# Kernel optimization log

Measured on AMD Instinct MI355X. Metric: run time of the kernel, lower is better.

The kernel has to match this reference:

```python
"""Four post-norm (DeepNorm) layers of a chunk-causal hybrid streaming encoder trunk.

Each layer: x -> LN(alpha*x + W_o[ sig(g_a)*up_a(HGRN2(x)) + sig(g_b)*up_b(S5(x)) ])
            x -> LN(alpha*x + PEER(x))
Input  x: (BATCH, SEQ, D_MODEL) float32.
Output  : (BATCH, SEQ, D_MODEL).
"""
import math
import jax, jax.numpy as jnp
from jax import lax
import numpy as np

D_MODEL = 2048
BATCH = 1
SEQ = 8192
DEPTH = 4

CHUNK = 64
A_HEADS = 8
A_KDIM = 128
A_VDIM = 128
A_KWIDTH = A_HEADS * A_KDIM
A_VWIDTH = A_HEADS * A_VDIM
B_GROUPS = 64
B_GROUP_CH = 16
B_STATE = 64
B_WIDTH = B_GROUPS * B_GROUP_CH
S5_DT_MIN = 1e-3
S5_DT_MAX = 1e-1
S5_EIG_CLIP = -1e-4
IN_SIZES = (A_KWIDTH, A_KWIDTH, A_VWIDTH, A_VWIDTH, B_WIDTH, D_MODEL, D_MODEL)
IN_COLS = sum(IN_SIZES)
IN_SPLITS = tuple(int(v) for v in np.cumsum(IN_SIZES)[:-1])
P_HEADS = 8
P_QDIM = 256
P_HALF = P_QDIM // 2
P_NKEYS = 128
P_NEXP = P_NKEYS * P_NKEYS
P_TOPK = 16
P_BLOCK = 128
ALPHA = (2.0 * DEPTH) ** 0.25
BETA = (8.0 * DEPTH) ** -0.25
LN_EPS = 1e-5
RMS_EPS = 1e-6


def layer_norm(x, g, b):
    xf = x.astype(jnp.float32)
    mu = jnp.mean(xf, axis=-1, keepdims=True)
    var = jnp.mean(jnp.square(xf - mu), axis=-1, keepdims=True)
    y = (xf - mu) * lax.rsqrt(var + LN_EPS) * g.astype(jnp.float32) + b.astype(jnp.float32)
    return y.astype(x.dtype)


def hgrn2_lower_bounds(lb_logits):
    p = jax.nn.softmax(lb_logits.astype(jnp.float32), axis=0)
    c = jnp.cumsum(p, axis=0)
    return c - c[0:1]


def hgrn2_mixer(q, fz, i, g, lb, norm_g):
    bsz, L, _ = q.shape
    nc = L // CHUNK
    f32 = jnp.float32
    q = q.astype(f32); fz = fz.astype(f32); i = i.astype(f32)
    logf = jnp.logaddexp(jnp.log(lb), jnp.log1p(-lb) + jax.nn.log_sigmoid(fz))
    k = -jnp.expm1(logf)

    def to_chunks(t, d):
        return jnp.moveaxis(t.reshape(bsz, nc, CHUNK, A_HEADS, d), 1, 0)

    qc = to_chunks(q, A_KDIM)
    kc = to_chunks(k, A_KDIM)
    vc = to_chunks(i, A_VDIM)
    bc = jnp.cumsum(to_chunks(logf, A_KDIM), axis=2)
    mask = jnp.tril(jnp.ones((CHUNK, CHUNK), dtype=bool))[None, :, :, None, None]

    def step(S, inp):
        qq, kk, vv, bb = inp
        b_last = bb[:, -1]
        o_inter = jnp.einsum('bthd,bhdv->bthv', qq * jnp.exp(bb), S)
        diff = bb[:, :, None] - bb[:, None, :]
        decay = jnp.exp(jnp.where(mask, diff, -jnp.inf))
        att = jnp.sum(qq[:, :, None] * kk[:, None, :] * decay, axis=-1)
        o_intra = jnp.einsum('btsh,bshv->bthv', att, vv)
        k_tail = kk * jnp.exp(b_last[:, None] - bb)
        S = jnp.exp(b_last)[..., None] * S + jnp.einsum('bshd,bshv->bhdv', k_tail, vv)
        return S, o_inter + o_intra

    S0 = jnp.zeros((bsz, A_HEADS, A_KDIM, A_VDIM), f32)
    _, o = lax.scan(step, S0, (qc, kc, vc, bc))
    o = jnp.moveaxis(o, 0, 1).reshape(bsz, L, A_HEADS, A_VDIM)
    o = o * lax.rsqrt(jnp.mean(jnp.square(o), axis=-1, keepdims=True) + RMS_EPS)
    o = o * norm_g.astype(f32).reshape(A_HEADS, A_VDIM)
    o = o.reshape(bsz, L, A_VWIDTH) * jax.nn.sigmoid(g.astype(f32))
    return o


def _complex_affine_combine(e1, e2):
    a1r, a1i, b1r, b1i = e1
    a2r, a2i, b2r, b2i = e2
    ar = a2r * a1r - a2i * a1i
    ai = a2r * a1i + a2i * a1r
    br = a2r * b1r - a2i * b1i + b2r
    bi = a2r * b1i + a2i * b1r + b2i
    return ar, ai, br, bi


def s5_mixer(u, lam_re, lam_im, log_step, b_re, b_im, c_re, c_im, d, w_glu):
    bsz, L, _ = u.shape
    f32 = jnp.float32
    uf = u.astype(f32).reshape(bsz, L, B_GROUPS, B_GROUP_CH)
    lr = jnp.minimum(lam_re.astype(f32), S5_EIG_CLIP)
    li = lam_im.astype(f32)
    dt = jnp.exp(log_step.astype(f32))[:, None]
    mag = jnp.exp(lr * dt)
    ar = mag * jnp.cos(li * dt)
    ai = mag * jnp.sin(li * dt)
    den = lr * lr + li * li
    nr = ar - 1.0
    zr = (nr * lr + ai * li) / den
    zi = (ai * lr - nr * li) / den
    br_, bi_ = b_re.astype(f32), b_im.astype(f32)
    bbr = zr[..., None] * br_ - zi[..., None] * bi_
    bbi = zr[..., None] * bi_ + zi[..., None] * br_
    bur = jnp.einsum('blgn,gpn->blgp', uf, bbr)
    bui = jnp.einsum('blgn,gpn->blgp', uf, bbi)
    a_r = jnp.broadcast_to(ar, bur.shape)
    a_i = jnp.broadcast_to(ai, bui.shape)
    _, _, xr, xi = lax.associative_scan(_complex_affine_combine, (a_r, a_i, bur, bui), axis=1)
    y = (jnp.einsum('blgp,gnp->blgn', xr, c_re.astype(f32))
         - jnp.einsum('blgp,gnp->blgn', xi, c_im.astype(f32))
         + d.astype(f32) * uf)
    y = jax.nn.gelu(y).reshape(bsz, L, B_WIDTH)
    h = y @ w_glu.astype(f32)
    return h[..., :B_WIDTH] * jax.nn.sigmoid(h[..., B_WIDTH:])


def peer_ffn(x, w_q, keys, u_tab, v_tab):
    bsz, L, _ = x.shape
    f32 = jnp.float32
    q = (x @ w_q).astype(f32).reshape(bsz, L, P_HEADS, P_QDIM)
    kf = keys.astype(f32)
    s1 = jnp.einsum('blhd,hnd->blhn', q[..., :P_HALF], kf[:, 0])
    s2 = jnp.einsum('blhd,hnd->blhn', q[..., P_HALF:], kf[:, 1])
    v1, i1 = lax.top_k(s1, P_TOPK)
    v2, i2 = lax.top_k(s2, P_TOPK)
    cand = (v1[..., :, None] + v2[..., None, :]).reshape(bsz, L, P_HEADS, P_TOPK * P_TOPK)
    cid = (i1[..., :, None] * P_NKEYS + i2[..., None, :]).reshape(bsz, L, P_HEADS, P_TOPK * P_TOPK)
    vals, pos = lax.top_k(cand, P_TOPK)
    eid = jnp.take_along_axis(cid, pos, axis=-1)
    gate = jax.nn.softmax(vals, axis=-1).astype(x.dtype)
    nb = L // P_BLOCK

    def blocks(t):
        return jnp.moveaxis(t.reshape((bsz, nb, P_BLOCK) + t.shape[2:]), 1, 0)

    def block_fn(args):
        xb, eb, gb = args
        ue = jnp.take(u_tab, eb, axis=0)
        ve = jnp.take(v_tab, eb, axis=0)
        act = jax.nn.gelu(jnp.einsum('btd,bthkd->bthk', xb, ue)) * gb
        return jnp.einsum('bthk,bthkd->btd', act, ve).astype(x.dtype)

    y = lax.map(block_fn, (blocks(x), blocks(eid), blocks(gate)))
    return jnp.moveaxis(y, 0, 1).reshape(bsz, L, D_MODEL)


def setup_inputs(seed: int = 0) -> dict:
    key = jax.random.key(seed)
    ks = jax.random.split(key, 24)
    f32 = jnp.float32
    nrm = lambda k, s, sc: jax.random.normal(k, s, f32) * sc
    n_idx = jnp.arange(B_STATE, dtype=f32) * math.pi
    return {
        'x': nrm(ks[0], (BATCH, SEQ, D_MODEL), 1.0),
        'w_in': nrm(ks[1], (DEPTH, D_MODEL, IN_COLS), D_MODEL ** -0.5),
        'hgrn_lb_logits': nrm(ks[2], (DEPTH, A_KWIDTH), 0.1),
        'hgrn_norm_g': 1.0 + nrm(ks[3], (DEPTH, A_VWIDTH), 0.02),
        's5_lambda_re': -0.5 + nrm(ks[4], (DEPTH, B_GROUPS, B_STATE), 0.01),
        's5_lambda_im': n_idx + nrm(ks[5], (DEPTH, B_GROUPS, B_STATE), 0.01),
        's5_log_step': jax.random.uniform(ks[6], (DEPTH, B_GROUPS), f32, math.log(S5_DT_MIN), math.log(S5_DT_MAX)),
        's5_b_re': nrm(ks[7], (DEPTH, B_GROUPS, B_STATE, B_GROUP_CH), (2.0 * B_GROUP_CH) ** -0.5),
        's5_b_im': nrm(ks[8], (DEPTH, B_GROUPS, B_STATE, B_GROUP_CH), (2.0 * B_GROUP_CH) ** -0.5),
        's5_c_re': nrm(ks[9], (DEPTH, B_GROUPS, B_GROUP_CH, B_STATE), (2.0 * B_STATE) ** -0.5),
        's5_c_im': nrm(ks[10], (DEPTH, B_GROUPS, B_GROUP_CH, B_STATE), (2.0 * B_STATE) ** -0.5),
        's5_d': nrm(ks[11], (DEPTH, B_GROUPS, B_GROUP_CH), 1.0),
        's5_w_glu': nrm(ks[12], (DEPTH, B_WIDTH, 2 * B_WIDTH), B_WIDTH ** -0.5),
        'w_up_a': nrm(ks[13], (DEPTH, A_VWIDTH, D_MODEL), BETA * A_VWIDTH ** -0.5),
        'w_up_b': nrm(ks[14], (DEPTH, B_WIDTH, D_MODEL), BETA * B_WIDTH ** -0.5),
        'w_o': nrm(ks[15], (DEPTH, D_MODEL, D_MODEL), BETA * D_MODEL ** -0.5),
        'ln1_g': 1.0 + nrm(ks[16], (DEPTH, D_MODEL), 0.02),
        'ln1_b': nrm(ks[17], (DEPTH, D_MODEL), 0.02),
        'peer_w_q': nrm(ks[18], (DEPTH, D_MODEL, P_HEADS * P_QDIM), D_MODEL ** -0.5),
        'peer_keys': nrm(ks[19], (DEPTH, P_HEADS, 2, P_NKEYS, P_HALF), P_HALF ** -0.5),
        'peer_u': nrm(ks[20], (DEPTH, P_NEXP, D_MODEL), D_MODEL ** -0.5),
        'peer_v': nrm(ks[21], (DEPTH, P_NEXP, D_MODEL), BETA * D_MODEL ** -0.5),
        'ln2_g': 1.0 + nrm(ks[22], (DEPTH, D_MODEL), 0.02),
        'ln2_b': nrm(ks[23], (DEPTH, D_MODEL), 0.02),
    }


def reference(x, w_in, hgrn_lb_logits, hgrn_norm_g, s5_lambda_re, s5_lambda_im, s5_log_step,
              s5_b_re, s5_b_im, s5_c_re, s5_c_im, s5_d, s5_w_glu, w_up_a, w_up_b, w_o,
              ln1_g, ln1_b, peer_w_q, peer_keys, peer_u, peer_v, ln2_g, ln2_b):
    lbs = hgrn2_lower_bounds(hgrn_lb_logits)
    for l in range(DEPTH):
        proj = x @ w_in[l]
        qa, fa, ia, ga, ub, gate_a, gate_b = jnp.split(proj, IN_SPLITS, axis=-1)
        oa = hgrn2_mixer(qa, fa, ia, ga, lbs[l], hgrn_norm_g[l]).astype(x.dtype)
        ob = s5_mixer(ub, s5_lambda_re[l], s5_lambda_im[l], s5_log_step[l], s5_b_re[l], s5_b_im[l],
                      s5_c_re[l], s5_c_im[l], s5_d[l], s5_w_glu[l]).astype(x.dtype)
        merged = (jax.nn.sigmoid(gate_a) * (oa @ w_up_a[l])
                  + jax.nn.sigmoid(gate_b) * (ob @ w_up_b[l]))
        x = layer_norm(ALPHA * x + merged @ w_o[l], ln1_g[l], ln1_b[l])
        y = peer_ffn(x, peer_w_q[l], peer_keys[l], peer_u[l], peer_v[l])
        x = layer_norm(ALPHA * x + y, ln2_g[l], ln2_b[l])
    return x
```

## Files before the change

kernel.hip:

```cpp
#include <hip/hip_runtime.h>
#include <cstdio>
#include <cstdint>

#define LAS __attribute__((address_space(3)))
#define GAS __attribute__((address_space(1)))
typedef unsigned short bf16;
typedef unsigned v4u __attribute__((ext_vector_type(4)));
typedef unsigned v2u __attribute__((ext_vector_type(2)));
typedef float f32x4 __attribute__((ext_vector_type(4)));
typedef float f32x2 __attribute__((ext_vector_type(2)));
typedef short bf16x8 __attribute__((ext_vector_type(8)));
typedef short s16x4 __attribute__((ext_vector_type(4)));

#ifndef ONE_LAUNCH
#define ONE_LAUNCH 1
#endif

constexpr int T = 8192, D = 2048, DEPTH = 4, NIN = 9216;
constexpr int AW = 1024;
constexpr int NCH = 128;
constexpr float ALPHA = 1.6817928305074290f;
constexpr float LN_EPS = 1e-5f, RMS_EPS = 1e-6f;
constexpr int NEXP = 16384;
constexpr int LP = 160;
constexpr int NSLOT = 24;

constexpr size_t MiB = 1u << 20;
constexpr size_t WS_CTL = 0, CTL_ZERO_BYTES = 32768;
constexpr size_t WS_WIN  = 1 * MiB;
constexpr size_t WS_WGLU = WS_WIN + 144 * MiB;
constexpr size_t WS_WUP  = WS_WGLU + 16 * MiB;
constexpr size_t WS_WO   = WS_WUP + 32 * MiB;
constexpr size_t WS_WQB  = WS_WO + 32 * MiB;
constexpr size_t WS_BK   = WS_WQB + 32 * MiB;
constexpr size_t WS_WPQ  = WS_BK + 4 * MiB;
constexpr size_t WS_LB   = WS_WPQ + 32 * MiB;
constexpr size_t WS_APOW = WS_LB + 1 * MiB;
constexpr size_t WS_BB   = WS_APOW + 9 * MiB;
constexpr size_t WS_KMAT = WS_BB + 2 * MiB;
constexpr size_t WS_PM   = WS_KMAT + 9 * MiB;
constexpr size_t WS_E    = WS_PM + 64 * MiB;
constexpr size_t WS_X32  = WS_E + 64 * MiB;
constexpr size_t WS_X1   = WS_X32 + 64 * MiB;
constexpr size_t WS_XB   = WS_X1 + 64 * MiB;
constexpr size_t WS_Q    = WS_XB + 32 * MiB;
constexpr size_t WS_KK   = WS_Q + 16 * MiB;
constexpr size_t WS_V    = WS_KK + 16 * MiB;
constexpr size_t WS_SG   = WS_V + 16 * MiB;
constexpr size_t WS_UB   = WS_SG + 16 * MiB;
constexpr size_t WS_LOGF = WS_UB + 16 * MiB;
constexpr size_t WS_GR   = WS_LOGF + 32 * MiB;
constexpr size_t WS_GB   = WS_GR + 32 * MiB;
constexpr size_t WS_U    = WS_GB + 32 * MiB;
constexpr size_t WS_SP   = WS_U + 64 * MiB;
constexpr size_t WS_BL   = WS_SP + 32 * MiB;
constexpr size_t WS_XLOC = WS_BL + 1 * MiB;
constexpr size_t WS_XS   = WS_XLOC + 4 * MiB;
constexpr size_t WS_OAB  = WS_XS + 4 * MiB;
constexpr size_t WS_YB   = WS_OAB + 32 * MiB;
constexpr size_t WS_MG   = WS_YB + 16 * MiB;
constexpr size_t WS_R    = WS_MG + 32 * MiB;
constexpr size_t WS_SC   = WS_R + 64 * MiB;
constexpr size_t WS_TBU  = WS_SC + 64 * MiB;
constexpr size_t WS_TBV  = WS_TBU + 256 * MiB;
constexpr size_t WS_SEID = WS_TBV + 256 * MiB;
constexpr size_t WS_SGATE= WS_SEID + 6 * MiB;
constexpr size_t WS_PACK = WS_SGATE + 4 * MiB;
constexpr size_t WS_START= WS_PACK + 6 * MiB;
constexpr size_t WS_PACK2= WS_START + 1 * MiB;
constexpr size_t WS_XBS  = WS_PACK2 + 13 * MiB;
constexpr size_t WS_END  = WS_XBS + 32 * MiB;
constexpr size_t WS_XH = WS_XBS;
constexpr size_t WS_XQ = WS_X1;
constexpr size_t WS_SX = WS_X1 + 16 * MiB;
constexpr size_t WS_SU = WS_X1 + 17 * MiB;
constexpr size_t WS_SW = WS_X1 + 18 * MiB;
constexpr size_t WS_WP8 = WS_WQB;
constexpr size_t WS_WG8 = WS_X32;
constexpr size_t WS_SWG = WS_X1 + 19 * MiB;
constexpr size_t WS_RH = WS_R;

constexpr int CW_TMO = 0, CW_CODE = 1;
constexpr int CW_BAR = 4096;

constexpr int RING_BYTES = 131072;
constexpr int LDSCTL_OFF = RING_BYTES, MISC_OFF = LDSCTL_OFF + 320;
constexpr int LDS_BYTES = 147456;

#define LDS_WAIT() asm volatile("s_waitcnt lgkmcnt(0)" ::: "memory")
#define VM_WAIT() asm volatile("s_waitcnt vmcnt(0)" ::: "memory")
__device__ __forceinline__ unsigned cvt_pk_bf16(float lo, float hi) { unsigned r; asm volatile("v_cvt_pk_bf16_f32 %0, %1, %2" : "=v"(r) : "v"(lo), "v"(hi)); return r; }
typedef _Float16 h2_t __attribute__((ext_vector_type(2)));
__device__ __forceinline__ unsigned cvt_pk_f16a(float lo, float hi) { unsigned r; asm volatile("v_cvt_pk_f16_f32 %0, %1, %2" : "=v"(r) : "v"(lo), "v"(hi)); return r; }
__device__ __forceinline__ unsigned cvt_pk_f16(float lo, float hi) { h2_t p; p.x = (_Float16)lo; p.y = (_Float16)hi; return __builtin_bit_cast(unsigned, p); }
__device__ __forceinline__ float dot2h(unsigned a, unsigned b, float c) { return __builtin_amdgcn_fdot2(__builtin_bit_cast(h2_t, a), __builtin_bit_cast(h2_t, b), c, false); }
__device__ __forceinline__ unsigned pkfmab(unsigned a, unsigned w, unsigned c) { const h2_t wv = __builtin_bit_cast(h2_t, w); const h2_t b = {wv.x, wv.x};
    return __builtin_bit_cast(unsigned, __builtin_elementwise_fma(__builtin_bit_cast(h2_t, a), b, __builtin_bit_cast(h2_t, c))); }
__device__ __forceinline__ unsigned pkfmah(unsigned a, unsigned b, unsigned c) { return __builtin_bit_cast(unsigned, __builtin_elementwise_fma(__builtin_bit_cast(h2_t, a), __builtin_bit_cast(h2_t, b), __builtin_bit_cast(h2_t, c))); }
__device__ __forceinline__ float bf_lo(unsigned u) { return __uint_as_float(u << 16); }
__device__ __forceinline__ float bf_hi(unsigned u) { return __uint_as_float(u & 0xffff0000u); }
__device__ __forceinline__ float bf2f(bf16 b) { return __uint_as_float(((unsigned)b) << 16); }
__device__ __forceinline__ bf16 f2bf(float f) { return (bf16)(cvt_pk_bf16(f, 0.f) & 0xffffu); }
__device__ __forceinline__ float fexp(float x) { return __builtin_amdgcn_exp2f(x * 1.4426950408889634f); }
__device__ __forceinline__ float flog(float x) { return __builtin_amdgcn_logf(x) * 0.6931471805599453f; }
__device__ __forceinline__ float frcp(float x) { return __builtin_amdgcn_rcpf(x); }
__device__ __forceinline__ float gelu_tanh(float x) {
    const float u = 1.5957691216057308f * (x + 0.044715f * x * x * x);
    const float uc = fminf(fmaxf(u, -60.f), 60.f);
    return x * frcp(1.f + fexp(-uc));
}
__device__ __forceinline__ int lane_id() { int r; asm volatile("v_mbcnt_lo_u32_b32 %0, -1, 0\n\tv_mbcnt_hi_u32_b32 %0, -1, %0" : "=v"(r)); return r; }
__device__ __forceinline__ float wave_sum(float v) {
#pragma unroll
    for (int o = 1; o < 64; o <<= 1) v += __shfl_xor(v, o);
    return v;
}

__device__ __forceinline__ void vlaunder(int& a, int& b) { asm volatile("" : "+v"(a), "+v"(b)); }
template <class P> __device__ __forceinline__ P* opq(P* p) { asm volatile("" : "+s"(p)); return p; }
__device__ __forceinline__ unsigned char* opqg(unsigned char* p) { GAS unsigned char* g = (GAS unsigned char*)p; asm volatile("" : "+s"(g)); return (unsigned char*)g; }
#define GP(T, p) ((T*)(GAS T*)(p))

namespace pg8 {
#define PG8_LAS __attribute__((address_space(3)))
typedef unsigned short bf16_t;
constexpr int BM = 256, BK = 64, HALF = 128, HTB = HALF * BK * 2, STAGE_BYTES = 8 * HTB, NXCD = 8, WGM = 8;

__host__ __device__ __forceinline__ int lds_byte(int r, int c) { const int st = (r >> 4) * 2 + (c >> 5), rr = r & 15, cc = c & 31, ob = rr * 64 + cc * 2; return st * 1024 + (ob ^ (((ob >> 9) & 1) << 5)); }
__host__ __device__ __forceinline__ void stage_rc(int b, int& R, int& C) { const int st = b / 1024, sb = b % 1024, swz = sb ^ (((sb >> 9) & 1) << 5); R = (st >> 1) * 16 + swz / 64; C = (st & 1) * 32 + (swz % 64) / 2; }
__host__ __device__ __forceinline__ int perm32(int rho) { const int n = rho >> 4, i = rho & 15; return 8 * (i >> 2) + 4 * n + (i & 3); }

struct Unit { int pm, pn; };
struct Gemm { const bf16_t* A; const bf16_t* Bt; int M, N, K, lda, ldb, bkoff; long blstride; };

struct StaticOrder {
    int nM, nN, nwg, G, c;
    __host__ __device__ void init(int M, int N, int G_, int c_) { nM = M / BM; nN = N / BM; nwg = nM * nN; G = G_; c = c_; }
    __host__ __device__ bool next(int i, Unit& u) const {
        const long L = (long)i * G + c; if (L >= nwg) return false;
        int wgid = (int)L; { const int q = nwg / NXCD, r = nwg % NXCD, xcd = wgid % NXCD, off = wgid / NXCD; wgid = (xcd < r ? xcd * (q + 1) : r * (q + 1) + (xcd - r) * q) + off; }
        const int nig = WGM * nN, gid = wgid / nig, fm = gid * WGM, gsz = (nM - fm) < WGM ? (nM - fm) : WGM;
        u.pm = fm + ((wgid % nig) % gsz); u.pn = (wgid % nig) / gsz; return true;
    }
    __device__ __forceinline__ void a_ready(const Unit&) const {}
    __device__ __forceinline__ void done(const Unit&) const {}
};

struct OffOrder {
    StaticOrder b; int pn0;
    __device__ void init(int M, int N, int G_, int c_, int pn0_) { b.init(M, N, G_, c_); pn0 = pn0_; }
    __device__ bool next(int i, Unit& u) const { if (!b.next(i, u)) return false; u.pn += pn0; return true; }
    __device__ __forceinline__ void a_ready(const Unit&) const {}
    __device__ __forceinline__ void done(const Unit&) const {}
};
struct ListOrder {
    int base, cnt, x, pn0;
    __device__ bool next(int i, Unit& u) const { if (i >= cnt) return false; const int id = base + i; u.pm = 4 * x + (id & 3); u.pn = pn0 + (id >> 2); return true; }
    __device__ __forceinline__ void a_ready(const Unit&) const {}
    __device__ __forceinline__ void done(const Unit&) const {}
};
struct PairOrder {
    int c, c0, nN, nwg;
    __device__ bool next(int i, Unit& u) const { if (c < c0 || i >= 2) return false; const int id = (c - c0) * 2 + i; if (id >= nwg) return false; u.pm = id / nN; u.pn = id % nN; return true; }
    __device__ __forceinline__ void a_ready(const Unit&) const {}
    __device__ __forceinline__ void done(const Unit&) const {}
};
typedef f32x4 Acc[2][2][4][2];

typedef _Float16 f16x8 __attribute__((ext_vector_type(8)));
typedef int i32x4 __attribute__((ext_vector_type(4)));
template <class Epi, class Sched, bool ALIGN_EPI = false, bool F16 = false, bool ASL = false, bool I8 = false>
__device__ __forceinline__ void gemm_phase(PG8_LAS unsigned char* lds, const Gemm g, const Sched& S, const Epi& E, int wv) {
    int tid_ = wv * 64 + lane_id(); asm volatile("" : "+v"(tid_));
    const int tid = tid_, wid = __builtin_amdgcn_readfirstlane(tid >> 6), lane = tid & 63, wr = wid >> 2, wc = wid & 3, fr = lane & 15, fq = lane >> 4;
    const int K = g.K, nt = K / BK;
    unsigned voffA[2], voffB[2];
#pragma unroll
    for (int i = 0; i < 2; ++i) { int R, C; stage_rc(tid * 16 + i * 8192, R, C); const int Rb = Epi::PERM ? ((R & ~31) + perm32(R & 31)) : R;
        voffA[i] = ASL ? (unsigned)(((C >> 5) * g.lda + R) * 64 + (C & 31) * 2) : (unsigned)(R * g.lda + C) * 2u; voffB[i] = (unsigned)(Rb * g.ldb + C) * 2u; }
    const size_t kstep = (size_t)(BK * 2), kstepA = ASL ? (size_t)g.lda * 128 : (size_t)(BK * 2);
    const size_t hstepA = ASL ? (size_t)HALF * 64 : (size_t)HALF * g.lda * 2, hstepB = (size_t)HALF * g.ldb * 2;
    const size_t tstepA = 2 * hstepA, tstepB = 2 * hstepB;
    const unsigned ldsw = (unsigned)wid * 1024u;
    const int aoff = lds_byte(wr * 64 + fr, fq * 8), boff = lds_byte(wc * 32 + fr, fq * 8);
#define PG8_SA(b, h) (((b) * 2 + (h)) * HTB)
#define PG8_SB(b, h) ((4 + (b) * 2 + (h)) * HTB)
#define PG8_STAGE(bufoff, gbase, voff) do { _Pragma("unroll") for (int _i = 0; _i < 2; ++_i) \
        __builtin_amdgcn_global_load_lds((const unsigned*)((const char*)(gbase) + (voff)[_i]), (PG8_LAS unsigned*)(lds + (bufoff) + ldsw + _i * 8192), 16, 0, 0); } while (0)
#define PG8_LDA(dst, b, h) do { _Pragma("unroll") for (int m = 0; m < 4; ++m) _Pragma("unroll") for (int k = 0; k < 2; ++k) dst[m][k] = *(const PG8_LAS bf16x8*)(lds + PG8_SA(b, h) + aoff + m * 2048 + k * 1024); } while (0)
#define PG8_LDB(dst, b, h) do { _Pragma("unroll") for (int n = 0; n < 2; ++n) _Pragma("unroll") for (int k = 0; k < 2; ++k) dst[n][k] = *(const PG8_LAS bf16x8*)(lds + PG8_SB(b, h) + boff + n * 2048 + k * 1024); } while (0)
#define PG8_MMA(ai, bj, At, Bt) do { __builtin_amdgcn_s_setprio(1); _Pragma("unroll") for (int m = 0; m < 4; ++m) _Pragma("unroll") for (int n = 0; n < 2; ++n) _Pragma("unroll") for (int k = 0; k < 2; ++k) \
        { if constexpr (I8) acc[ai][bj][m][n] = __builtin_bit_cast(f32x4, __builtin_amdgcn_mfma_i32_16x16x64_i8(__builtin_bit_cast(i32x4, Bt[n][k]), __builtin_bit_cast(i32x4, At[m][k]), __builtin_bit_cast(i32x4, acc[ai][bj][m][n]), 0, 0, 0)); \
          else if constexpr (F16) acc[ai][bj][m][n] = __builtin_amdgcn_mfma_f32_16x16x32_f16(__builtin_bit_cast(f16x8, Bt[n][k]), __builtin_bit_cast(f16x8, At[m][k]), acc[ai][bj][m][n], 0, 0, 0); \
          else acc[ai][bj][m][n] = __builtin_amdgcn_mfma_f32_16x16x32_bf16(Bt[n][k], At[m][k], acc[ai][bj][m][n], 0, 0, 0); } __builtin_amdgcn_s_setprio(0); } while (0)
#define PG8_WAIT_V(n) asm volatile("s_waitcnt vmcnt(" #n ")" ::: "memory")
#define PG8_WAIT_L(n) asm volatile("s_waitcnt lgkmcnt(" #n ")" ::: "memory")
#define PG8_BAR __builtin_amdgcn_s_barrier()
#define PG8_SCHED __builtin_amdgcn_sched_barrier(0)
    Unit cur, nxt; int ui = 0;
    if (!S.next(0, cur)) return;
    Acc acc;
#pragma unroll
    for (int a = 0; a < 2; ++a)
#pragma unroll
        for (int b = 0; b < 2; ++b)
#pragma unroll
            for (int m = 0; m < 4; ++m)
#pragma unroll
                for (int n = 0; n < 2; ++n) acc[a][b][m][n] = (f32x4){0.f, 0.f, 0.f, 0.f};
    bf16x8 At[4][2], B0[2][2], B1[2][2];
    const char* cA = (const char*)g.A + (size_t)cur.pm * tstepA;
    const char* cB = (const char*)g.Bt + (size_t)cur.pn * tstepB + ((size_t)(cur.pm & 7) * g.bkoff + (size_t)(cur.pm >> 3) * g.blstride) * 2;
    S.a_ready(cur);
    PG8_STAGE(PG8_SB(0, 0), cB, voffB); PG8_STAGE(PG8_SB(0, 1), cB + hstepB, voffB); PG8_STAGE(PG8_SA(0, 0), cA, voffA); PG8_STAGE(PG8_SA(0, 1), cA + hstepA, voffA);
    if (wr == 1) PG8_BAR;
    PG8_WAIT_V(2); PG8_BAR;
    PG8_STAGE(PG8_SB(1, 0), cB + kstep, voffB); PG8_STAGE(PG8_SA(1, 0), cA + kstepA, voffA); PG8_STAGE(PG8_SB(1, 1), cB + hstepB + kstep, voffB);
    PG8_WAIT_V(6); PG8_BAR;
    for (;;) {
        const bool has_next = S.next(ui + 1, nxt);
        const char* nA = has_next ? (const char*)g.A + (size_t)nxt.pm * tstepA : cA;
        const char* nB = has_next ? (const char*)g.Bt + (size_t)nxt.pn * tstepB + ((size_t)(nxt.pm & 7) * g.bkoff + (size_t)(nxt.pm >> 3) * g.blstride) * 2 : cB;
        for (int t = 0; t < nt; t += 2) {
            const bool last = (t == nt - 2);
            const char* a1 = cA + (size_t)(t + 1) * kstepA;
            const char* a2 = last ? nA : cA + (size_t)(t + 2) * kstepA; const char* b2 = last ? nB : cB + (size_t)(t + 2) * kstep;
            const char* a3 = a2 + kstepA; const char* b3 = b2 + kstep;
            if (last && has_next) S.a_ready(nxt);
            PG8_LDB(B0, 0, 0); PG8_LDB(B1, 0, 1); PG8_SCHED; PG8_LDA(At, 0, 0); PG8_STAGE(PG8_SA(1, 1), a1 + hstepA, voffA);
            PG8_WAIT_V(8); PG8_WAIT_L(0); PG8_BAR; PG8_MMA(0, 0, At, B0); PG8_MMA(0, 1, At, B1); PG8_BAR; PG8_SCHED;
            PG8_LDA(At, 0, 1); PG8_STAGE(PG8_SB(0, 0), b2, voffB); PG8_STAGE(PG8_SB(0, 1), b2 + hstepB, voffB); PG8_STAGE(PG8_SA(0, 0), a2, voffA);
            PG8_WAIT_V(8); PG8_WAIT_L(0); PG8_BAR; PG8_MMA(1, 0, At, B0); PG8_MMA(1, 1, At, B1); PG8_BAR; PG8_SCHED;
            PG8_LDB(B0, 1, 0); PG8_LDB(B1, 1, 1); PG8_SCHED; PG8_LDA(At, 1, 0); PG8_STAGE(PG8_SA(0, 1), a2 + hstepA, voffA);
            PG8_WAIT_V(8); PG8_WAIT_L(0); PG8_BAR; PG8_MMA(0, 0, At, B0); PG8_MMA(0, 1, At, B1); PG8_BAR; PG8_SCHED;
            PG8_LDA(At, 1, 1); PG8_STAGE(PG8_SB(1, 0), b3, voffB); PG8_STAGE(PG8_SB(1, 1), b3 + hstepB, voffB); PG8_STAGE(PG8_SA(1, 0), a3, voffA);
            PG8_WAIT_V(8); PG8_WAIT_L(0); PG8_BAR; PG8_MMA(1, 0, At, B0); PG8_MMA(1, 1, At, B1); PG8_BAR; PG8_SCHED;
            if constexpr (Epi::HAS_MID) { if (t + 2 == (nt >> 1)) E.mid(acc, cur, wr, wc, fr, fq); }
        }
        if constexpr (ALIGN_EPI) { if (wr == 0) PG8_BAR; }
        E(acc, cur, wr, wc, fr, fq); S.done(cur);
// ... 116 lines not shown
#pragma unroll
                for (int bj = 0; bj < 2; ++bj) { const i32x4 i0 = __builtin_bit_cast(i32x4, acc[ai][bj][m][0]), i1 = __builtin_bit_cast(i32x4, acc[ai][bj][m][1]);
                    const f32x4 v0 = (f32x4){(float)i0[0], (float)i0[1], (float)i0[2], (float)i0[3]} * sx[ai][m] * sw[bj][0], v1 = (f32x4){(float)i1[0], (float)i1[1], (float)i1[2], (float)i1[3]} * sx[ai][m] * sw[bj][1];
                    v4u w; w.x = cvt_pk_bf16(v0[0], v0[1]); w.y = cvt_pk_bf16(v0[2], v0[3]); w.z = cvt_pk_bf16(v1[0], v1[1]); w.w = cvt_pk_bf16(v1[2], v1[3]);
                    *(v4u*)(rowp + bj * HALF) = w; } }
    }
};
struct EpiBf16 {
    static constexpr bool PERM = true, HAS_MID = false;
    bf16_t* O; int ldc;
    __device__ __forceinline__ void operator()(const Acc& acc, const Unit& u, int wr, int wc, int fr, int fq) const {
        vlaunder(fr, fq);
        const int row0 = u.pm * BM + wr * 64 + fr, col0 = u.pn * BM + wc * 32 + 8 * fq;
#pragma unroll
        for (int ai = 0; ai < 2; ++ai)
#pragma unroll
            for (int m = 0; m < 4; ++m) { bf16_t* rowp = O + (size_t)(row0 + ai * HALF + m * 16) * ldc + col0;
#pragma unroll
                for (int bj = 0; bj < 2; ++bj) { const f32x4 v0 = acc[ai][bj][m][0], v1 = acc[ai][bj][m][1];
                    v4u w; w.x = cvt_pk_bf16(v0[0], v0[1]); w.y = cvt_pk_bf16(v0[2], v0[3]); w.z = cvt_pk_bf16(v1[0], v1[1]); w.w = cvt_pk_bf16(v1[2], v1[3]);
                    *(v4u*)(rowp + bj * HALF) = w; } }
    }
};
struct EpiIn {
    static constexpr bool PERM = true, HAS_MID = false;
    bf16_t *Q, *KK, *V, *SG, *UB, *GR, *GB; float* LOGF; const float* lb;
    __device__ __forceinline__ void operator()(const Acc& acc, const Unit& u, int wr, int wc, int fr, int fq) const {
        vlaunder(fr, fq);
        const int row0 = u.pm * BM + wr * 64 + fr;
        const int pn = u.pn;
        if (pn >= 20) {
            const int col0 = (pn - 20) * 128 + wc * 32 + 8 * fq;
#pragma unroll
            for (int ai = 0; ai < 2; ++ai)
#pragma unroll
                for (int m = 0; m < 4; ++m) { const size_t ro = (size_t)(row0 + ai * HALF + m * 16) * 2048 + col0;
                    float rr[8], gg[8];
#pragma unroll
                    for (int n = 0; n < 2; ++n)
#pragma unroll
                        for (int x = 0; x < 4; ++x) { const float za = fminf(fmaxf(acc[ai][0][m][n][x], -30.f), 30.f), zb = fminf(fmaxf(acc[ai][1][m][n][x], -30.f), 30.f);
                            const float ea = fexp(-za), eb = fexp(-zb); gg[n * 4 + x] = frcp(1.f + eb); rr[n * 4 + x] = (1.f + eb) * frcp(1.f + ea); }
                    v4u w; w.x = cvt_pk_bf16(rr[0], rr[1]); w.y = cvt_pk_bf16(rr[2], rr[3]); w.z = cvt_pk_bf16(rr[4], rr[5]); w.w = cvt_pk_bf16(rr[6], rr[7]);
                    *(v4u*)(GR + ro) = w;
                    w.x = cvt_pk_bf16(gg[0], gg[1]); w.y = cvt_pk_bf16(gg[2], gg[3]); w.z = cvt_pk_bf16(gg[4], gg[5]); w.w = cvt_pk_bf16(gg[6], gg[7]);
                    *(v4u*)(GB + ro) = w; }
            return;
        }
        const int sec = pn >> 2, col0 = (pn & 3) * 256 + wc * 32 + 8 * fq;
        if (sec == 1) {
#pragma unroll
            for (int bj = 0; bj < 2; ++bj) {
                const f32x4 l0 = *(const f32x4*)(lb + col0 + bj * HALF), l1 = *(const f32x4*)(lb + col0 + bj * HALF + 4);
#pragma unroll
                for (int ai = 0; ai < 2; ++ai)
#pragma unroll
                    for (int m = 0; m < 4; ++m) { const size_t ro = (size_t)(row0 + ai * HALF + m * 16) * 1024 + col0 + bj * HALF;
                        float lf[8], kk[8];
#pragma unroll
                        for (int n = 0; n < 2; ++n)
#pragma unroll
                            for (int x = 0; x < 4; ++x) { const float z = fminf(fmaxf(acc[ai][bj][m][n][x], -30.f), 30.f); const float lbv = n ? l1[x] : l0[x];
                                const float e = fexp(-z), s = frcp(1.f + e); const float f = lbv + (1.f - lbv) * s;
                                lf[n * 4 + x] = flog(f); kk[n * 4 + x] = (1.f - lbv) * (e * s); }
                        *(f32x4*)(LOGF + ro) = (f32x4){lf[0], lf[1], lf[2], lf[3]}; *(f32x4*)(LOGF + ro + 4) = (f32x4){lf[4], lf[5], lf[6], lf[7]};
                        v4u w; w.x = cvt_pk_bf16(kk[0], kk[1]); w.y = cvt_pk_bf16(kk[2], kk[3]); w.z = cvt_pk_bf16(kk[4], kk[5]); w.w = cvt_pk_bf16(kk[6], kk[7]);
                        *(v4u*)(KK + ro) = w; }
            }
            return;
        }
        bf16_t* dst = sec == 0 ? Q : (sec == 2 ? V : (sec == 3 ? SG : UB));
        const bool sig = (sec == 3);
#pragma unroll
        for (int ai = 0; ai < 2; ++ai)
#pragma unroll
            for (int m = 0; m < 4; ++m) { bf16_t* rowp = dst + (size_t)(row0 + ai * HALF + m * 16) * 1024 + col0;
#pragma unroll
                for (int bj = 0; bj < 2; ++bj) { f32x4 v0 = acc[ai][bj][m][0], v1 = acc[ai][bj][m][1];
                    if (sig) {
#pragma unroll
                        for (int x = 0; x < 4; ++x) { v0[x] = frcp(1.f + fexp(-fminf(fmaxf(v0[x], -30.f), 30.f))); v1[x] = frcp(1.f + fexp(-fminf(fmaxf(v1[x], -30.f), 30.f))); } }
                    v4u w; w.x = cvt_pk_bf16(v0[0], v0[1]); w.y = cvt_pk_bf16(v0[2], v0[3]); w.z = cvt_pk_bf16(v1[0], v1[1]); w.w = cvt_pk_bf16(v1[2], v1[3]);
                    *(v4u*)(rowp + bj * HALF) = w; } }
    }
};
struct EpiGlu {
    static constexpr bool PERM = true, HAS_MID = false;
    bf16_t* O; int ldc;
    __device__ __forceinline__ void operator()(const Acc& acc, const Unit& u, int wr, int wc, int fr, int fq) const {
        vlaunder(fr, fq);
        const int row0 = u.pm * BM + wr * 64 + fr, col0 = u.pn * 128 + wc * 32 + 8 * fq;
#pragma unroll
        for (int ai = 0; ai < 2; ++ai)
#pragma unroll
            for (int m = 0; m < 4; ++m) { float o[8];
#pragma unroll
                for (int n = 0; n < 2; ++n)
#pragma unroll
                    for (int x = 0; x < 4; ++x) { const float h2 = fminf(fmaxf(acc[ai][1][m][n][x], -30.f), 30.f); o[n * 4 + x] = acc[ai][0][m][n][x] * frcp(1.f + fexp(-h2)); }
                v4u w; w.x = cvt_pk_bf16(o[0], o[1]); w.y = cvt_pk_bf16(o[2], o[3]); w.z = cvt_pk_bf16(o[4], o[5]); w.w = cvt_pk_bf16(o[6], o[7]);
                *(v4u*)(O + (size_t)(row0 + ai * HALF + m * 16) * ldc + col0) = w; }
    }
};
struct EpiUp {
    static constexpr bool PERM = true, HAS_MID = true;
    bf16_t* O; const bf16_t *GR, *GB;
    __device__ __forceinline__ void scale(Acc& acc, const bf16_t* G, const Unit& u, int wr, int wc, int fr, int fq) const {
        vlaunder(fr, fq);
        const int row0 = u.pm * BM + wr * 64 + fr, col0 = u.pn * BM + wc * 32 + 8 * fq;
#pragma unroll
        for (int ai = 0; ai < 2; ++ai) {
            v4u gw[4][2];
#pragma unroll
            for (int m = 0; m < 4; ++m)
#pragma unroll
                for (int bj = 0; bj < 2; ++bj) gw[m][bj] = *(const v4u*)(G + (size_t)(row0 + ai * HALF + m * 16) * 2048 + col0 + bj * HALF);
            __builtin_amdgcn_sched_barrier(0);
#pragma unroll
            for (int m = 0; m < 4; ++m) {
#pragma unroll
                for (int bj = 0; bj < 2; ++bj) { const v4u w = gw[m][bj];
                    acc[ai][bj][m][0] *= (f32x4){bf_lo(w.x), bf_hi(w.x), bf_lo(w.y), bf_hi(w.y)};
                    acc[ai][bj][m][1] *= (f32x4){bf_lo(w.z), bf_hi(w.z), bf_lo(w.w), bf_hi(w.w)}; } }
            __builtin_amdgcn_sched_barrier(0); }
    }
    __device__ __forceinline__ void mid(Acc& acc, const Unit& u, int wr, int wc, int fr, int fq) const { scale(acc, GR, u, wr, wc, fr, fq); }
    __device__ __forceinline__ void operator()(Acc& acc, const Unit& u, int wr, int wc, int fr, int fq) const {
        scale(acc, GB, u, wr, wc, fr, fq);
        const int row0 = u.pm * BM + wr * 64 + fr, col0 = u.pn * BM + wc * 32 + 8 * fq;
#pragma unroll
        for (int ai = 0; ai < 2; ++ai)
#pragma unroll
            for (int m = 0; m < 4; ++m) { bf16_t* rowp = O + (size_t)(row0 + ai * HALF + m * 16) * 2048 + col0;
#pragma unroll
                for (int bj = 0; bj < 2; ++bj) { const f32x4 v0 = acc[ai][bj][m][0], v1 = acc[ai][bj][m][1];
                    v4u w; w.x = cvt_pk_bf16(v0[0], v0[1]); w.y = cvt_pk_bf16(v0[2], v0[3]); w.z = cvt_pk_bf16(v1[0], v1[1]); w.w = cvt_pk_bf16(v1[2], v1[3]);
                    *(v4u*)(rowp + bj * HALF) = w; } }
    }
};
}

#define XB_TMO      128
#define XB_XCNT(j)  (256  + 64 * (j))
#define XB_XSUB(j)  (1280 + 64 * (j))
#define XB_XGEN(j)  (2304 + 64 * (j))
#define XB_TOP      3328
#define XB_TOPGEN   3392
#define XCD_BAR_WORDS 3456
#define XB_SPIN_CAP (1u << 20)

__device__ __forceinline__ unsigned xb_ld(unsigned* p)              { return __hip_atomic_load(p, __ATOMIC_RELAXED, __HIP_MEMORY_SCOPE_AGENT); }
__device__ __forceinline__ unsigned xb_add(unsigned* p, unsigned v) { return __hip_atomic_fetch_add(p, v, __ATOMIC_RELAXED, __HIP_MEMORY_SCOPE_AGENT); }
__device__ __forceinline__ unsigned xb_xcc_id() { return (unsigned)__builtin_amdgcn_s_getreg((3 << 11) | 20) & 0xFu; }
#define XB_SPIN(cond, bar) do { unsigned _sp = 0; while (cond) { __builtin_amdgcn_s_sleep(1); \
    if ((++_sp & 255u) == 0u) { if (xb_ld(&(bar)[XB_TMO])) break; if (_sp > XB_SPIN_CAP) { atomicAdd(&(bar)[XB_TMO], 1u); break; } } } } while (0)

struct XcdBarrier { unsigned* bar; unsigned x; volatile LAS unsigned* st; };

__device__ __forceinline__ XcdBarrier xcd_barrier_post(unsigned* bar, volatile LAS unsigned* st, bool leader) {
    XcdBarrier b; b.bar = bar; b.x = xb_xcc_id(); b.st = st;
    if (leader) (void)xb_add(&bar[XB_XCNT(b.x)], 1u);
    return b;
}
__device__ __forceinline__ void xcd_barrier_complete(unsigned* bar, unsigned x, unsigned& nloc, unsigned& nx) {
    const unsigned G = gridDim.x * gridDim.y * gridDim.z;
    unsigned sum, cnt, mine, sp = 0u;
// ... 891 lines not shown
            const unsigned w0 = q0 == 0 ? stw[0] : (q0 == 1 ? stw[1] : (q0 == 2 ? stw[2] : stw[3])), w1 = q1 == 0 ? stw[0] : (q1 == 1 ? stw[1] : (q1 == 2 ? stw[2] : stw[3]));
            const int s_c = (int)((w0 >> ((c & 3) * 8)) & 255u);
            const int s_n = (c < 15) ? (int)((w1 >> (((c + 1) & 3) * 8)) & 255u) : 128;
            const int n_c = s_n - s_c;
            unsigned Ln[NSLOT];
            const int cn = (c < 15) ? c + 1 : c;
            { const v4u* lp = (const v4u*)(PACK2 + (t * 16 + cn) * NSLOT);
#pragma unroll
              for (int s = 0; s < NSLOT / 4; ++s) { const v4u q = lp[s]; Ln[4 * s] = q.x; Ln[4 * s + 1] = q.y; Ln[4 * s + 2] = q.z; Ln[4 * s + 3] = q.w; } }
            if (c < 15) peer_dma(F, gsl0 + (size_t)cn * 1024 * 32, bo ^ 65536);
            const int wmax = wave_max_i(min(n_c, NSLOT));
#pragma unroll
            for (int g = 0; g < NSLOT / 2; ++g) {
                if (2 * g < wmax) {
                    v4u v4[2][4]; unsigned a2[2];
#pragma unroll
                    for (int q = 0; q < 2; ++q) { const int s = 2 * g + q; const unsigned w = Lc[s];
                        a2[q] = w;
                        const int a0 = bo + (int)(w >> 16);
#pragma unroll
                        for (int j = 0; j < 4; ++j) v4[q][j] = *(const LAS v4u*)(F.lds + a0 + j * 16384); }
#pragma unroll
                    for (int q = 0; q < 2; ++q)
#pragma unroll
                        for (int j = 0; j < 4; ++j) {
                            acc[4 * j + 0] = pkfmab(v4[q][j].x, a2[q], acc[4 * j + 0]); acc[4 * j + 1] = pkfmab(v4[q][j].y, a2[q], acc[4 * j + 1]);
                            acc[4 * j + 2] = pkfmab(v4[q][j].z, a2[q], acc[4 * j + 2]); acc[4 * j + 3] = pkfmab(v4[q][j].w, a2[q], acc[4 * j + 3]); }
                }
            }
            for (int s = NSLOT; s < n_c; ++s) {
                const unsigned w = PACK[t * LP + s_c + s]; const unsigned a2 = w;
                const int a0 = bo + (int)(w >> 16);
#pragma unroll
                for (int j = 0; j < 4; ++j) { const v4u v4 = *(const LAS v4u*)(F.lds + a0 + j * 16384);
                    acc[4 * j + 0] = pkfmab(v4.x, a2, acc[4 * j + 0]); acc[4 * j + 1] = pkfmab(v4.y, a2, acc[4 * j + 1]);
                    acc[4 * j + 2] = pkfmab(v4.z, a2, acc[4 * j + 2]); acc[4 * j + 3] = pkfmab(v4.w, a2, acc[4 * j + 3]); }
            }
            VM_WAIT(); __syncthreads();
#pragma unroll
            for (int s = 0; s < NSLOT; ++s) Lc[s] = Ln[s];
        }
        const v4u* xp = (const v4u*)(XS + ((size_t)ds * T + t) * 32); v4u* rp = (v4u*)(RS + ((size_t)ds * T + t) * 32);
        v4u xw4[4];
#pragma unroll
        for (int j = 0; j < 4; ++j) xw4[j] = xp[j];
#pragma unroll
        for (int j = 0; j < 4; ++j) { const v4u xw = xw4[j]; const unsigned xx[4] = {xw.x, xw.y, xw.z, xw.w}; unsigned o[4];
#pragma unroll
            for (int k = 0; k < 4; ++k) { const h2_t xv = __builtin_bit_cast(h2_t, xx[k]), yv = __builtin_bit_cast(h2_t, acc[4 * j + k]);
                o[k] = cvt_pk_f16((float)xv.x * ALPHA + (float)yv.x, (float)xv.y * ALPHA + (float)yv.y); }
            rp[j] = (v4u){o[0], o[1], o[2], o[3]}; }
    }
}

constexpr int PH_PER_LAYER = 13, N_PHASES = 2 + DEPTH * PH_PER_LAYER;
__global__ void __launch_bounds__(512, 2) fwd_kernel(Args args) {
    extern __shared__ __attribute__((aligned(16))) unsigned char lds[];
    Frame F;
    F.lds = (LAS unsigned char*)lds;
    F.wave = __builtin_amdgcn_readfirstlane((int)threadIdx.x >> 6); F.tid = 0; F.lane = 0;
    F.G = gridDim.x; { const int bx = blockIdx.x; F.vcu = (F.G % 8 == 0) ? (bx % 8) * (F.G / 8) + bx / 8 : bx; }
    F.ws = args.ws; F.ka = (const __attribute__((address_space(4))) Args*)__builtin_amdgcn_kernarg_segment_ptr();
    unsigned char* ws = args.ws;
    for (int u = F.wave * 64 + lane_id(); u < (LDS_BYTES - LDSCTL_OFF) / 4; u += 512) ((LAS unsigned*)(F.lds + LDSCTL_OFF))[u] = 0u;
    __syncthreads();
    XcdBarrier bar; bar.bar = (unsigned*)(ws + WS_CTL) + CW_BAR; bar.x = 0; bar.st = nullptr;
    const int lo = args.ph_lo, hi = args.ph_hi;
    if (hi - lo > 1) bar = xcd_barrier_post((unsigned*)(ws + WS_CTL) + CW_BAR, (volatile LAS unsigned*)(F.lds + MISC_OFF) + 8, F.wave == 0 && lane_id() == 0);
#ifndef PHMASK
#define PHMASK 0xFFF
#endif
#define EN(i) ((PHMASK >> (i)) & 1)
#ifndef RPT
#define RPT 0
#endif
#define REP(i) for (int _r = 0; _r <= ((RPT >> (i)) & 1); ++_r)
#define IN(k) (lo <= (k) && (k) < hi)
#define SEAM(k) do { if (IN((k) + 1)) xcd_barrier(bar, F.wave); } while (0)

    if (EN(10) && IN(0)) { REP(13) { phase_prologue_a(F); } SEAM(0); }
    if (EN(11) && IN(1)) REP(14) {
        phase_prologue_b(F);
        unsigned char* ws = opqg(args.ws);
        quant_rows(F, (const bf16*)(ws + WS_WIN), 4096, NIN, 5120, ws + WS_WG8, (float*)(ws + WS_SWG));
        int kc = 256; asm volatile("" : "+s"(kc));
        pg8::Gemm g{(const bf16*)(ws + WS_BK), (const bf16*)(ws + WS_WQB), DEPTH * 2048, 2048, kc, 256, 2048, 256, (long)2048 * 2048};
        pg8::StaticOrder S; S.init(DEPTH * 2048, 2048, F.G, (int)blockIdx.x);
        pg8::EpiF16 E{(bf16*)(ws + WS_WPQ), 2048};
        pg8::gemm_phase<pg8::EpiF16, pg8::StaticOrder, true>(F.lds, g, S, E, F.wave);
        if (_r == ((RPT >> 14) & 1)) SEAM(1);
    }
    for (int l = 0; l < DEPTH; ++l) {
        const int pb = 2 + l * PH_PER_LAYER;
        if (EN(0) && IN(pb + 0)) REP(0) {
            unsigned char* ws = opqg(args.ws);
            pg8::Gemm g{(const bf16*)(ws + WS_XH), (const bf16*)(ws + WS_WIN) + (size_t)l * NIN * D, T, NIN, D, T, D, 0, 0};
            pg8::EpiIn E{(bf16*)(ws + WS_Q), (bf16*)(ws + WS_KK), (bf16*)(ws + WS_V), (bf16*)(ws + WS_SG), (bf16*)(ws + WS_UB), (bf16*)(ws + WS_GR), (bf16*)(ws + WS_GB),
                         (float*)(ws + WS_LOGF), (const float*)(ws + WS_LB) + l * AW};
            if (F.G == 256) {
                const int x = (int)blockIdx.x & 7, j = (int)blockIdx.x >> 3;
                pg8::ListOrder Sf{j < 16 ? 3 * j : 48 + 2 * (j - 16), j < 16 ? 3 : 2, x, 0};
                pg8::gemm_phase<pg8::EpiIn, pg8::ListOrder, true, true, true>(F.lds, g, Sf, E, F.wave);
                pg8::Gemm g8{(const bf16*)(ws + WS_XQ), (const bf16*)(ws + WS_WG8) + ((size_t)l * 4096 - 20 * 256) * 1024, T, NIN, 1024, T, 1024, 0, 0};
                pg8::ListOrder Si{j < 16 ? j : 16 + 3 * (j - 16), j < 16 ? 1 : 3, x, 20};
                pg8::EpiGate8 E8{(bf16*)(ws + WS_GR), (bf16*)(ws + WS_GB), (const float*)(ws + WS_SX), (const float*)(ws + WS_SWG) + l * 4096};
                pg8::gemm_phase<pg8::EpiGate8, pg8::ListOrder, true, false, true, true>(F.lds, g8, Si, E8, F.wave);
            } else {
                pg8::StaticOrder S; S.init(T, NIN, F.G, (int)blockIdx.x);
                pg8::gemm_phase<pg8::EpiIn, pg8::StaticOrder, true, true, true>(F.lds, g, S, E, F.wave);
            }
            if (_r == ((RPT >> 0) & 1)) SEAM(pb + 0);
        }
        if (EN(1) && IN(pb + 1)) { REP(1) { REP(17) { phase_hgrn_local(F, l); } REP(18) { phase_s5_local(F, l); } } if (l == 0) { unsigned char* ws = opqg(args.ws); quant_rows(F, (const bf16*)(ws + WS_WPQ), 2048, 2048, 0, ws + WS_WP8, (float*)(ws + WS_SW)); } SEAM(pb + 1); }
        if (EN(2) && IN(pb + 2)) { REP(2) { phase_scan(F, l); } SEAM(pb + 2); }
        if (EN(3) && IN(pb + 3)) { REP(3) { REP(15) { phase_hgrn_out(F, l); } REP(16) { phase_s5_out(F, l); } } SEAM(pb + 3); }
        if (EN(4) && IN(pb + 4)) REP(4) {
            unsigned char* ws = opqg(args.ws);
            pg8::Gemm g{(const bf16*)(ws + WS_YB), (const bf16*)(ws + WS_WGLU) + (size_t)l * 2048 * 1024, T, 2048, 1024, 1024, 1024, 0, 0};
            pg8::EpiGlu E{(bf16*)(ws + WS_OAB) + 1024, 2048};
            pg8::StaticOrder S; S.init(T, 2048, F.G, (int)blockIdx.x);
            pg8::gemm_phase<pg8::EpiGlu, pg8::StaticOrder, true>(F.lds, g, S, E, F.wave);
            if (_r == ((RPT >> 4) & 1)) SEAM(pb + 4);
        }
        if (EN(5) && IN(pb + 5)) REP(5) {
            unsigned char* ws = opqg(args.ws);
            pg8::Gemm g{(const bf16*)(ws + WS_OAB), (const bf16*)(ws + WS_WUP) + (size_t)l * 2048 * 2048, T, 2048, 2048, 2048, 2048, 0, 0};
            pg8::StaticOrder S; S.init(T, 2048, F.G, (int)blockIdx.x);
            pg8::EpiUp E{(bf16*)(ws + WS_MG), (const bf16*)(ws + WS_GR), (const bf16*)(ws + WS_GB)};
            pg8::gemm_phase<pg8::EpiUp, pg8::StaticOrder, true>(F.lds, g, S, E, F.wave);
            if (_r == ((RPT >> 5) & 1)) SEAM(pb + 5);
        }
        if (EN(6) && IN(pb + 6)) REP(6) {
            unsigned char* ws = opqg(args.ws);
            pg8::Gemm g{(const bf16*)(ws + WS_MG), (const bf16*)(ws + WS_WO) + (size_t)l * 2048 * 2048, T, 2048, 2048, 2048, 2048, 0, 0};
            pg8::StaticOrder S; S.init(T, 2048, F.G, (int)blockIdx.x);
            pg8::EpiResH E{(bf16*)(ws + WS_RH), (const bf16*)(ws + WS_XH)};
            pg8::gemm_phase<pg8::EpiResH, pg8::StaticOrder, true>(F.lds, g, S, E, F.wave);
            if (_r == ((RPT >> 6) & 1)) SEAM(pb + 6);
        }
        if (EN(7) && IN(pb + 7)) { REP(7) { phase_ln(F, l, 0); } SEAM(pb + 7); }
        if (EN(8) && IN(pb + 8)) REP(8) {
            unsigned char* ws = opqg(args.ws);
            pg8::Gemm g{(const bf16*)(ws + WS_XQ), (const bf16*)(ws + WS_WP8) + (size_t)l * 2048 * 1024, T, 2048, 1024, T, 1024, 0, 0};
            pg8::StaticOrder S; S.init(T, 2048, F.G, (int)blockIdx.x);
            pg8::EpiSc8 E{(bf16*)(ws + WS_SC), (const float*)(ws + WS_SX), (const float*)(ws + WS_SW) + l * 2048};
            pg8::gemm_phase<pg8::EpiSc8, pg8::StaticOrder, true, false, true, true>(F.lds, g, S, E, F.wave);
            if (_r == ((RPT >> 8) & 1)) SEAM(pb + 8);
        }
        if (EN(9) && IN(pb + 9)) { REP(9) { phase_topk(F, l); } SEAM(pb + 9); }
        if (EN(9) && IN(pb + 10)) { REP(10) { phase_peer_u(F, l); } SEAM(pb + 10); }
        if (EN(9) && IN(pb + 11)) { REP(11) { phase_peer_v(F, l); } SEAM(pb + 11); }
        if (EN(9) && IN(pb + 12)) { REP(12) { phase_ln(F, l, 1); } SEAM(pb + 12); }
    }
#undef IN
#undef SEAM
}

extern "C" void kernel_launch(void* const* d_in, const int* in_sizes, int n_in, void* d_out, int out_size, void* d_ws, size_t ws_size, hipStream_t stream) {
    static int grid = 0;
    if (grid == 0) {
        if (n_in != 24 || out_size != T * D || ws_size < WS_END) { fprintf(stderr, "kernel_launch: unexpected sizes (n_in %d out %d ws %zu need %zu)\n", n_in, out_size, ws_size, (size_t)WS_END); grid = -1; return; }
        int dev = 0, cus = 0, per_cu = 0;
        if (hipGetDevice(&dev) != hipSuccess || hipDeviceGetAttribute(&cus, hipDeviceAttributeMultiprocessorCount, dev) != hipSuccess) { grid = -1; return; }
        if (hipFuncSetAttribute((const void*)fwd_kernel, hipFuncAttributeMaxDynamicSharedMemorySize, LDS_BYTES) != hipSuccess) { fprintf(stderr, "kernel_launch: hipFuncSetAttribute failed\n"); grid = -1; return; }
        if (hipOccupancyMaxActiveBlocksPerMultiprocessor(&per_cu, (const void*)fwd_kernel, 512, LDS_BYTES) != hipSuccess || per_cu < 1)
            fprintf(stderr, "kernel_launch: occupancy query reports %d\n", per_cu);
        (void)hipGetLastError();
        grid = cus;
    }
    if (grid < 0) return;
    if (hipMemsetAsync((char*)d_ws + WS_CTL, 0, CTL_ZERO_BYTES, stream) != hipSuccess) return;
    Args a{};
    for (int i = 0; i < 24; ++i) a.in[i] = (const float*)d_in[i];
    a.out = (float*)d_out; a.ws = (unsigned char*)d_ws;
#if ONE_LAUNCH
    a.ph_lo = 0; a.ph_hi = N_PHASES;
    hipLaunchKernelGGL(fwd_kernel, dim3(grid), dim3(512), LDS_BYTES, stream, a);
#else
    for (int p = 0; p < N_PHASES; ++p) { a.ph_lo = p; a.ph_hi = p + 1; hipLaunchKernelGGL(fwd_kernel, dim3(grid), dim3(512), LDS_BYTES, stream, a); }
#endif
}
```

Measured before the change: 4.878 ms.

## Run most of the input projection GEMM in int8 with dequantizing epilogue

```diff
diff --git a/kernel.hip b/kernel.hip
--- a/kernel.hip
+++ b/kernel.hip
@@ -76,7 +76,7 @@
 constexpr size_t WS_SU = WS_X1 + 17 * MiB;
 constexpr size_t WS_SW = WS_X1 + 18 * MiB;
 constexpr size_t WS_WP8 = WS_WQB;
-constexpr size_t WS_WG8 = WS_X32;
+constexpr size_t WS_WG8 = WS_TBU + 128 * MiB;
 constexpr size_t WS_SWG = WS_X1 + 19 * MiB;
 constexpr size_t WS_RH = WS_R;
 
@@ -154,8 +154,8 @@
     __device__ __forceinline__ void done(const Unit&) const {}
 };
 struct ListOrder {
-    int base, cnt, x, pn0;
-    __device__ bool next(int i, Unit& u) const { if (i >= cnt) return false; const int id = base + i; u.pm = 4 * x + (id & 3); u.pn = pn0 + (id >> 2); return true; }
+    int base, cnt, x, pn0, hole;
+    __device__ bool next(int i, Unit& u) const { if (i >= cnt) return false; const int id = base + i; u.pm = 4 * x + (id & 3); int t = pn0 + (id >> 2); if (hole && t >= 4) t += 4; u.pn = t; return true; }
     __device__ __forceinline__ void a_ready(const Unit&) const {}
     __device__ __forceinline__ void done(const Unit&) const {}
 };
@@ -438,6 +438,31 @@
                         for (int x = 0; x < 4; ++x) { v0[x] = frcp(1.f + fexp(-fminf(fmaxf(v0[x], -30.f), 30.f))); v1[x] = frcp(1.f + fexp(-fminf(fmaxf(v1[x], -30.f), 30.f))); } }
                     v4u w; w.x = cvt_pk_bf16(v0[0], v0[1]); w.y = cvt_pk_bf16(v0[2], v0[3]); w.z = cvt_pk_bf16(v1[0], v1[1]); w.w = cvt_pk_bf16(v1[2], v1[3]);
                     *(v4u*)(rowp + bj * HALF) = w; } }
+    }
+};
+struct EpiIn8 {
+    static constexpr bool PERM = true, HAS_MID = false;
+    EpiIn base; const float* SXp; const float* SWp;
+    __device__ __forceinline__ void operator()(Acc& acc, const Unit& u, int wr, int wc, int fr, int fq) const {
+        { int fr_ = fr, fq_ = fq; vlaunder(fr_, fq_);
+          const int row0 = u.pm * BM + wr * 64 + fr_, w0 = u.pn * BM + wc * 32 + 8 * fq_;
+          f32x4 sw[2][2]; float sx[2][4];
+#pragma unroll
+          for (int bj = 0; bj < 2; ++bj) { sw[bj][0] = *(const f32x4*)(SWp + w0 + bj * HALF); sw[bj][1] = *(const f32x4*)(SWp + w0 + bj * HALF + 4); }
+#pragma unroll
+          for (int ai = 0; ai < 2; ++ai)
+#pragma unroll
+              for (int m = 0; m < 4; ++m) sx[ai][m] = SXp[row0 + ai * HALF + m * 16];
+#pragma unroll
+          for (int ai = 0; ai < 2; ++ai)
+#pragma unroll
+              for (int bj = 0; bj < 2; ++bj)
+#pragma unroll
+                  for (int m = 0; m < 4; ++m)
+#pragma unroll
+                      for (int n = 0; n < 2; ++n) { const i32x4 iv = __builtin_bit_cast(i32x4, acc[ai][bj][m][n]);
+                          acc[ai][bj][m][n] = (f32x4){(float)iv[0], (float)iv[1], (float)iv[2], (float)iv[3]} * sx[ai][m] * sw[bj][n]; } }
+        base(acc, u, wr, wc, fr, fq);
     }
 };
 struct EpiGlu {
@@ -1495,7 +1520,7 @@
     if (EN(11) && IN(1)) REP(14) {
         phase_prologue_b(F);
         unsigned char* ws = opqg(args.ws);
-        quant_rows(F, (const bf16*)(ws + WS_WIN), 4096, NIN, 5120, ws + WS_WG8, (float*)(ws + WS_SWG));
+        quant_rows(F, (const bf16*)(ws + WS_WIN), NIN, NIN, 0, ws + WS_WG8, (float*)(ws + WS_SWG));
         int kc = 256; asm volatile("" : "+s"(kc));
         pg8::Gemm g{(const bf16*)(ws + WS_BK), (const bf16*)(ws + WS_WQB), DEPTH * 2048, 2048, kc, 256, 2048, 256, (long)2048 * 2048};
         pg8::StaticOrder S; S.init(DEPTH * 2048, 2048, F.G, (int)blockIdx.x);
@@ -1512,12 +1537,12 @@
                          (float*)(ws + WS_LOGF), (const float*)(ws + WS_LB) + l * AW};
             if (F.G == 256) {
                 const int x = (int)blockIdx.x & 7, j = (int)blockIdx.x >> 3;
-                pg8::ListOrder Sf{j < 16 ? 3 * j : 48 + 2 * (j - 16), j < 16 ? 3 : 2, x, 0};
+                pg8::ListOrder Sf{j, j < 16 ? 1 : 0, x, 4, 0};
                 pg8::gemm_phase<pg8::EpiIn, pg8::ListOrder, true, true, true>(F.lds, g, Sf, E, F.wave);
-                pg8::Gemm g8{(const bf16*)(ws + WS_XQ), (const bf16*)(ws + WS_WG8) + ((size_t)l * 4096 - 20 * 256) * 1024, T, NIN, 1024, T, 1024, 0, 0};
-                pg8::ListOrder Si{j < 16 ? j : 16 + 3 * (j - 16), j < 16 ? 1 : 3, x, 20};
-                pg8::EpiGate8 E8{(bf16*)(ws + WS_GR), (bf16*)(ws + WS_GB), (const float*)(ws + WS_SX), (const float*)(ws + WS_SWG) + l * 4096};
-                pg8::gemm_phase<pg8::EpiGate8, pg8::ListOrder, true, false, true, true>(F.lds, g8, Si, E8, F.wave);
+                pg8::Gemm g8{(const bf16*)(ws + WS_XQ), (const bf16*)(ws + WS_WG8) + (size_t)l * NIN * 1024, T, NIN, 1024, T, 1024, 0, 0};
+                pg8::ListOrder Si{j < 16 ? 3 * j : 48 + 5 * (j - 16), j < 16 ? 3 : 5, x, 0, 1};
+                pg8::EpiIn8 E8{E, (const float*)(ws + WS_SX), (const float*)(ws + WS_SWG) + l * NIN};
+                pg8::gemm_phase<pg8::EpiIn8, pg8::ListOrder, true, false, true, true>(F.lds, g8, Si, E8, F.wave);
             } else {
                 pg8::StaticOrder S; S.init(T, NIN, F.G, (int)blockIdx.x);
                 pg8::gemm_phase<pg8::EpiIn, pg8::StaticOrder, true, true, true>(F.lds, g, S, E, F.wave);
```

Result: faster. 4.675 ms (-4.2%).
